# Kernel optimization log

Measured on AMD Instinct MI355X. Metric: run time of the kernel, lower is better.

Reference implementation:

```python
"""Hybrid decoder layer with parallel head groups (Hymba-style), adaLN-conditioned.

Inputs:  x (BATCH, SEQ, D_MODEL) residual stream, c (BATCH, D_MODEL) per-sequence conditioning,
         plus per-layer parameters stacked on a leading DEPTH axis.
Output:  (BATCH, SEQ, D_MODEL).

Per layer:
  mixer sub-layer : adaLN(RMSNorm(x)) -> one combined input projection whose columns are split into
                    [MoBA q | k | v | RG-LRU x-branch | RG-LRU gate-branch];
                    head group A: width-4 causal depthwise conv -> RG-LRU (associative scan) * gelu(gate)
                    head group B: QK-normed NoPE block-sparse attention with learned top-3 block choice
                    each group RMS-normalised, concatenated, one output projection, adaLN gate, residual.
  channel sub-layer: adaLN(RMSNorm(x)) -> up-projection -> width-3 causal depthwise conv -> SiLU-gated
                    product -> down-projection, adaLN gate, residual.
"""
import jax, jax.numpy as jnp
from jax import lax

D_MODEL = 1024
BATCH = 4
SEQ = 8192
DEPTH = 1

ATTN_HEADS = 8
HEAD_DIM = 64
ATTN_WIDTH = ATTN_HEADS * HEAD_DIM
MOBA_BLOCK = 256
MOBA_TOPK = 3
Q_CHUNK = 32
LRU_WIDTH = D_MODEL - ATTN_WIDTH
LRU_HEADS = 8
LRU_HEAD_DIM = LRU_WIDTH // LRU_HEADS
LRU_CONV = 4
LRU_C = 8.0
N_IN = 3 * ATTN_WIDTH + 2 * LRU_WIDTH
D_FF = 2816
FFN_CONV = 3
N_MOD = 6
EPS = 1e-6


def rmsnorm(x, g):
    xf = x.astype(jnp.float32)
    y = xf * lax.rsqrt(jnp.mean(xf * xf, axis=-1, keepdims=True) + EPS)
    return (y * g.astype(jnp.float32)).astype(x.dtype)


def causal_dwconv(x, w, b):
    K = w.shape[0]
    S = x.shape[1]
    xp = jnp.pad(x, ((0, 0), (K - 1, 0), (0, 0)))
    y = xp[:, 0:S] * w[0]
    for j in range(1, K):
        y = y + xp[:, j:j + S] * w[j]
    return y + b


def rg_lru(xb, w_a, b_a, w_x, b_x, lam):
    B, S, _ = xb.shape
    xh = xb.reshape(B, S, LRU_HEADS, LRU_HEAD_DIM)
    r = jax.nn.sigmoid(jnp.einsum('bshi,hij->bshj', xh, w_a).reshape(B, S, LRU_WIDTH) + b_a)
    i = jax.nn.sigmoid(jnp.einsum('bshi,hij->bshj', xh, w_x).reshape(B, S, LRU_WIDTH) + b_x)
    log_a = -LRU_C * r.astype(jnp.float32) * jax.nn.softplus(-lam.astype(jnp.float32))
    a = jnp.exp(log_a)
    u = jnp.sqrt(-jnp.expm1(2.0 * log_a)) * (i * xb).astype(jnp.float32)

    def combine(left, right):
        a1, b1 = left
        a2, b2 = right
        return a1 * a2, a2 * b1 + b2

    _, h = lax.associative_scan(combine, (a, u), axis=1)
    return h.astype(xb.dtype)


def moba_attention(q, k, v):
    B, S, H, Dh = q.shape
    nb = -(-S // MOBA_BLOCK)
    s_pad = nb * MOBA_BLOCK
    pad = ((0, 0), (0, s_pad - S), (0, 0), (0, 0))
    q, k, v = [jnp.pad(t, pad).transpose(0, 2, 1, 3) for t in (q, k, v)]
    k_blk = k.reshape(B, H, nb, MOBA_BLOCK, Dh)
    v_blk = v.reshape(B, H, nb, MOBA_BLOCK, Dh)
    k_mean = jnp.mean(k_blk.astype(jnp.float32), axis=3)
    gate = jnp.einsum('bhsd,bhnd->bhsn', q.astype(jnp.float32), k_mean)
    q_blk_id = jnp.arange(s_pad) // MOBA_BLOCK
    past = jnp.arange(nb)[None, :] < q_blk_id[:, None]
    gate = jnp.where(past, gate, -jnp.inf)
    n_sel = min(MOBA_TOPK, nb)
    top_v, top_i = lax.top_k(gate, n_sel)
    sel_valid = jnp.isfinite(top_v)
    own = jnp.broadcast_to(q_blk_id[None, None, :, None], (B, H, s_pad, 1)).astype(top_i.dtype)
    blk_idx = jnp.concatenate([top_i, own], axis=-1)
    blk_valid = jnp.concatenate([sel_valid, jnp.ones(own.shape, dtype=bool)], axis=-1)

    nc = s_pad // Q_CHUNK

    def to_chunks(t):
        return jnp.moveaxis(t.reshape(B, H, nc, Q_CHUNK, *t.shape[3:]), 2, 0)

    bi = jnp.arange(B)[:, None, None, None]
    hi = jnp.arange(H)[None, :, None, None]
    offs = jnp.arange(MOBA_BLOCK)
    scale = Dh ** -0.5

    def chunk_attn(args):
        c_idx, qc, idx, valid = args
        kg = k_blk[bi, hi, idx]
        vg = v_blk[bi, hi, idx]
        s = jnp.einsum('bhqd,bhqnkd->bhqnk', qc, kg).astype(jnp.float32) * scale
        q_pos = c_idx * Q_CHUNK + jnp.arange(Q_CHUNK)
        k_pos = idx[..., None] * MOBA_BLOCK + offs
        mask = valid[..., None] & (k_pos <= q_pos[:, None, None])
        s = jnp.where(mask, s, -jnp.inf)
        p = jax.nn.softmax(s.reshape(B, H, Q_CHUNK, -1), axis=-1).reshape(s.shape)
        return jnp.einsum('bhqnk,bhqnkd->bhqd', p.astype(vg.dtype), vg)

    out = lax.map(chunk_attn, (jnp.arange(nc), to_chunks(q), to_chunks(blk_idx), to_chunks(blk_valid)))
    out = jnp.moveaxis(out, 0, 2).reshape(B, H, s_pad, Dh)[:, :, :S]
    return out.transpose(0, 2, 1, 3).reshape(B, S, H * Dh)


def setup_inputs(seed: int = 0) -> dict:
    key = jax.random.key(seed)
    ks = jax.random.split(key, 24)
    f32 = jnp.float32
    nrm = lambda k, shape, s: jax.random.normal(k, shape, f32) * s
    gain = lambda k, shape: 1.0 + 0.02 * jax.random.normal(k, shape, f32)
    u = jax.random.uniform(ks[14], (DEPTH, LRU_WIDTH), f32, 0.9, 0.999)
    a_base = u ** (1.0 / LRU_C)
    lru_lambda = jnp.log(a_base) - jnp.log1p(-a_base)
    return {
        "x": jax.random.normal(ks[0], (BATCH, SEQ, D_MODEL), f32),
        "c": jax.random.normal(ks[1], (BATCH, D_MODEL), f32),
        "w_ada": nrm(ks[2], (DEPTH, D_MODEL, N_MOD * D_MODEL), 0.5 * D_MODEL ** -0.5),
        "b_ada": nrm(ks[3], (DEPTH, N_MOD * D_MODEL), 0.02),
        "norm1_g": gain(ks[4], (DEPTH, D_MODEL)),
        "w_in": nrm(ks[5], (DEPTH, D_MODEL, N_IN), D_MODEL ** -0.5),
        "q_norm_g": gain(ks[6], (DEPTH, HEAD_DIM)),
        "k_norm_g": gain(ks[7], (DEPTH, HEAD_DIM)),
        "lru_conv_w": nrm(ks[8], (DEPTH, LRU_CONV, LRU_WIDTH), LRU_CONV ** -0.5),
        "lru_conv_b": nrm(ks[9], (DEPTH, LRU_WIDTH), 0.02),
        "lru_wa": nrm(ks[10], (DEPTH, LRU_HEADS, LRU_HEAD_DIM, LRU_HEAD_DIM), LRU_HEAD_DIM ** -0.5),
        "lru_ba": nrm(ks[11], (DEPTH, LRU_WIDTH), 0.02),
        "lru_wx": nrm(ks[12], (DEPTH, LRU_HEADS, LRU_HEAD_DIM, LRU_HEAD_DIM), LRU_HEAD_DIM ** -0.5),
        "lru_bx": nrm(ks[13], (DEPTH, LRU_WIDTH), 0.02),
        "lru_lambda": lru_lambda,
        "lru_out_g": gain(ks[15], (DEPTH, LRU_WIDTH)),
        "attn_out_g": gain(ks[16], (DEPTH, ATTN_WIDTH)),
        "w_out": nrm(ks[17], (DEPTH, D_MODEL, D_MODEL), D_MODEL ** -0.5),
        "norm2_g": gain(ks[18], (DEPTH, D_MODEL)),
        "w_up": nrm(ks[19], (DEPTH, D_MODEL, 2 * D_FF), D_MODEL ** -0.5),
        "ffn_conv_w": nrm(ks[20], (DEPTH, FFN_CONV, 2 * D_FF), FFN_CONV ** -0.5),
        "ffn_conv_b": nrm(ks[21], (DEPTH, 2 * D_FF), 0.02),
        "w_down": nrm(ks[22], (DEPTH, D_FF, D_MODEL), D_FF ** -0.5),
    }


def reference(x, c, w_ada, b_ada, norm1_g, w_in, q_norm_g, k_norm_g, lru_conv_w, lru_conv_b,
              lru_wa, lru_ba, lru_wx, lru_bx, lru_lambda, lru_out_g, attn_out_g, w_out,
              norm2_g, w_up, ffn_conv_w, ffn_conv_b, w_down):
    B, S, D = x.shape
    for l in range(DEPTH):
        mod = (c @ w_ada[l] + b_ada[l])[:, None, :]
        sh1, sc1, g1, sh2, sc2, g2 = jnp.split(mod, N_MOD, axis=-1)

        h = rmsnorm(x, norm1_g[l]) * (1.0 + sc1) + sh1
        z = h @ w_in[l]
        q, k, v, xr, gr = jnp.split(
            z, [ATTN_WIDTH, 2 * ATTN_WIDTH, 3 * ATTN_WIDTH, 3 * ATTN_WIDTH + LRU_WIDTH], axis=-1)
        q = rmsnorm(q.reshape(B, S, ATTN_HEADS, HEAD_DIM), q_norm_g[l])
        k = rmsnorm(k.reshape(B, S, ATTN_HEADS, HEAD_DIM), k_norm_g[l])
        v = v.reshape(B, S, ATTN_HEADS, HEAD_DIM)
        attn = moba_attention(q, k, v)
        xr = causal_dwconv(xr, lru_conv_w[l], lru_conv_b[l])
        lru = rg_lru(xr, lru_wa[l], lru_ba[l], lru_wx[l], lru_bx[l], lru_lambda[l]) * jax.nn.gelu(gr)
        mix = jnp.concatenate([rmsnorm(lru, lru_out_g[l]), rmsnorm(attn, attn_out_g[l])], axis=-1)
        x = x + g1 * (mix @ w_out[l])

        h2 = rmsnorm(x, norm2_g[l]) * (1.0 + sc2) + sh2
        up = causal_dwconv(h2 @ w_up[l], ffn_conv_w[l], ffn_conv_b[l])
        gate, val = jnp.split(up, 2, axis=-1)
        x = x + g2 * ((jax.nn.silu(gate) * val) @ w_down[l])
    return x
```

## Files before the change

### kernel.hip

```cpp
#include <hip/hip_runtime.h>
#include <cstdio>
#include <cstdint>

#define GAS __attribute__((address_space(1)))
#define LAS __attribute__((address_space(3)))
typedef unsigned short u16;
typedef short s16x8 __attribute__((ext_vector_type(8)));
typedef _Float16 f16x8 __attribute__((ext_vector_type(8)));
typedef __bf16 bf16x8_t __attribute__((ext_vector_type(8)));
typedef float f32x2 __attribute__((ext_vector_type(2)));
typedef float f32x4 __attribute__((ext_vector_type(4)));
typedef float f32x16 __attribute__((ext_vector_type(16)));
typedef unsigned u32x4 __attribute__((ext_vector_type(4)));
typedef unsigned u32x2 __attribute__((ext_vector_type(2)));
typedef GAS unsigned gu32;
#define RLX_AGENT __ATOMIC_RELAXED, __HIP_MEMORY_SCOPE_AGENT

constexpr int D_MODEL = 1024, BATCH = 4, SEQ = 8192, M_TOK = BATCH * SEQ;
constexpr int N_IN = 2560, D_FF = 2816, N_UP = 2 * D_FF, N_MOD = 6 * D_MODEL;
constexpr int NHEAD = 8, HD = 64, AW = 512, NBLK = 32, BLK = 256;
constexpr float EPS = 1e-6f;
constexpr float LOG2E = 1.4426950408889634f;

__device__ __forceinline__ unsigned cvt_pk_bf16(float lo, float hi) { unsigned r; asm volatile("v_cvt_pk_bf16_f32 %0, %1, %2" : "=v"(r) : "v"(lo), "v"(hi)); return r; }
__device__ __forceinline__ unsigned cvt_pk_f16(float lo, float hi) {
    const _Float16 a = (_Float16)lo, b = (_Float16)hi;
    return (unsigned)__builtin_bit_cast(unsigned short, a) | ((unsigned)__builtin_bit_cast(unsigned short, b) << 16);
}
__device__ __forceinline__ float bf_lo(unsigned w) { return __builtin_bit_cast(float, w << 16); }
__device__ __forceinline__ float bf_hi(unsigned w) { return __builtin_bit_cast(float, w & 0xffff0000u); }
__device__ __forceinline__ float sigmoidf_(float v) { return __builtin_amdgcn_rcpf(1.0f + __builtin_amdgcn_exp2f(-v * LOG2E)); }
__device__ __forceinline__ float gelu_tanh(float v) { const float y = 0.7978845608028654f * (v + 0.044715f * v * v * v); return v * sigmoidf_(2.0f * y); }
__device__ __forceinline__ float wave_sum(float v) {
#pragma unroll
    for (int o = 1; o < 64; o <<= 1) v += __shfl_xor(v, o);
    return v;
}

namespace pg8 {
constexpr int BM = 256, BK = 64, HALF = 128, HTB = HALF * BK * 2, STAGE_BYTES = 8 * HTB, NXCD = 8, WGM = 8;
__host__ __device__ __forceinline__ int lds_byte(int r, int c) { const int st = (r >> 4) * 2 + (c >> 5), rr = r & 15, cc = c & 31, ob = rr * 64 + cc * 2; return st * 1024 + (ob ^ (((ob >> 9) & 1) << 5)); }
__host__ __device__ __forceinline__ void stage_rc(int b, int& R, int& C) { const int st = b / 1024, sb = b % 1024, swz = sb ^ (((sb >> 9) & 1) << 5); R = (st >> 1) * 16 + swz / 64; C = (st & 1) * 32 + (swz % 64) / 2; }
__host__ __device__ __forceinline__ int perm32(int rho) { const int n = rho >> 4, i = rho & 15; return 8 * (i >> 2) + 4 * n + (i & 3); }

struct Unit { int pm, pn; };
struct Gemm { const u16* A; const u16* Bt; int M, N, K; };

struct StaticOrder {
    int nM, nN, nwg, G, c;
    __host__ __device__ void init(int M, int N, int G_, int c_) { nM = M / BM; nN = N / BM; nwg = nM * nN; G = G_; c = c_; }
    __host__ __device__ bool next(int i, Unit& u) const {
        const long L = (long)i * G + c; if (L >= nwg) return false;
        int wgid = (int)L; { const int q = nwg / NXCD, r = nwg % NXCD, xcd = wgid % NXCD, off = wgid / NXCD; wgid = (xcd < r ? xcd * (q + 1) : r * (q + 1) + (xcd - r) * q) + off; }
        const int nig = WGM * nN, gid = wgid / nig, fm = gid * WGM, gsz = (nM - fm) < WGM ? (nM - fm) : WGM;
        u.pm = fm + ((wgid % nig) % gsz); u.pn = (wgid % nig) / gsz; return true;
    }
    __device__ __forceinline__ void a_ready(const Unit&) const {}
    __device__ __forceinline__ void done(const Unit&) const {}
};

template <bool F16> __device__ __forceinline__ f32x4 mfma16(s16x8 a, s16x8 b, f32x4 c) {
    if constexpr (F16) return __builtin_amdgcn_mfma_f32_16x16x32_f16(__builtin_bit_cast(f16x8, a), __builtin_bit_cast(f16x8, b), c, 0, 0, 0);
    else return __builtin_amdgcn_mfma_f32_16x16x32_bf16(__builtin_bit_cast(bf16x8_t, a), __builtin_bit_cast(bf16x8_t, b), c, 0, 0, 0);
}

template <class Epi, class Sched, bool ALIGN_EPI, bool SP2, bool F16>
__device__ __forceinline__ void gemm_phase(LAS unsigned char* lds, const Gemm g, const Sched& S, const Epi& E) {
    int tid_ = threadIdx.x; asm volatile("" : "+v"(tid_));
    const int tid = tid_, wid = __builtin_amdgcn_readfirstlane(tid >> 6), lane = tid & 63, wr = wid >> 2, wc = wid & 3, fr = lane & 15, fq = lane >> 4;
    const int K = g.K, nt = K / BK;
    unsigned voffA, voffB;
    { int R, C; stage_rc(tid * 16, R, C); const int Rb = Epi::PERM ? ((R & ~31) + perm32(R & 31)) : R;
        voffA = (unsigned)(R * K + C) * 2u; voffB = (unsigned)(Rb * K + C) * 2u; }
    const unsigned rstep64 = (unsigned)(64 * K * 2);
    const size_t kstep = (size_t)(BK * 2);
    const size_t hstep = (size_t)HALF * K * 2;
    const size_t tstep = 2 * hstep;
    const unsigned ldsw = (unsigned)wid * 1024u;
    const int aoff = lds_byte(wr * 64 + fr, fq * 8), boff = lds_byte(wc * 32 + fr, fq * 8);
#define PG8_SA(b, h) (((b) * 2 + (h)) * HTB)
#define PG8_SB(b, h) ((4 + (b) * 2 + (h)) * HTB)
#define PG8_STAGE(bufoff, gbase, voff) do { _Pragma("unroll") for (int _i = 0; _i < 2; ++_i) \
        __builtin_amdgcn_global_load_lds((const unsigned*)((const char*)(gbase) + _i * rstep64 + (voff)), (LAS unsigned*)(lds + (bufoff) + ldsw + _i * 8192), 16, 0, 0); } while (0)
#define PG8_LDA(dst, b, h) do { _Pragma("unroll") for (int m = 0; m < 4; ++m) _Pragma("unroll") for (int k = 0; k < 2; ++k) dst[m][k] = *(const LAS s16x8*)(lds + PG8_SA(b, h) + aoff + m * 2048 + k * 1024); } while (0)
// ... 183 lines not shown
                    for (int n = 0; n < 2; ++n)
#pragma unroll
                        for (int i = 0; i < 4; ++i) { float v = cs[bj][n][i]; v += __shfl_xor(v, 1); v += __shfl_xor(v, 2); v += __shfl_xor(v, 4); v += __shfl_xor(v, 8);
                            if (fr == 0) atomicAdd(KM + (((size_t)(b * NBLK + blk) * NHEAD + head) * HD + 32 * bj + 8 * fq + 4 * n + i), v); }
            }
        } else if (type == 2) {
            const int hip = (fr >> 2) & 1, ep = 4 * (fr >> 3) + (fr & 3);
#pragma unroll
            for (int ai = 0; ai < 2; ++ai)
#pragma unroll
                for (int m = 0; m < 4; ++m) { const int kw = ai * HALF + wr * 64 + m * 16 + fr;
#pragma unroll
                    for (int bj = 0; bj < 2; ++bj)
#pragma unroll
                        for (int n = 0; n < 2; ++n) { const f32x4 x = acc[ai][bj][m][n]; const unsigned w0 = cvt_pk_bf16(x[0], x[1]), w1 = cvt_pk_bf16(x[2], x[3]);
                            u16* dst = VT + ((size_t)bh * NBLK + blk) * (BLK * HD) + (((((kw >> 5) * 2 + ((kw >> 4) & 1)) * 2 + bj) * 2 + hip) * 32 + 8 * fq + 4 * n) * 8 + ep;
                            dst[0] = (u16)(w0 & 0xffffu); dst[8] = (u16)(w0 >> 16); dst[16] = (u16)(w1 & 0xffffu); dst[24] = (u16)(w1 >> 16); } }
        } else {
            u16* O = type == 3 ? XR : GG;
#pragma unroll
            for (int ai = 0; ai < 2; ++ai)
#pragma unroll
                for (int m = 0; m < 4; ++m) { const int tok = tok0 + ai * HALF + m * 16; u16* rowp = O + (size_t)tok * AW + head * HD + 8 * fq;
#pragma unroll
                    for (int bj = 0; bj < 2; ++bj) { f32x4 v0 = acc[ai][bj][m][0], v1 = acc[ai][bj][m][1];
                        if (type == 4) {
#pragma unroll
                            for (int i = 0; i < 4; ++i) { v0[i] = gelu_tanh(v0[i]); v1[i] = gelu_tanh(v1[i]); } }
                        u32x4 w; w.x = cvt_pk_bf16(v0[0], v0[1]); w.y = cvt_pk_bf16(v0[2], v0[3]); w.z = cvt_pk_bf16(v1[0], v1[1]); w.w = cvt_pk_bf16(v1[2], v1[3]);
                        *(u32x4*)(rowp + 32 * bj) = w; } }
        }
    }
};
}
#ifndef ATT_DUP
#define ATT_DUP 0
#endif

constexpr size_t MiB = 1u << 20;
constexpr size_t WS_CTL = 0;
constexpr size_t WS_KM = 1 * MiB;
constexpr size_t CTL_ZERO_BYTES = 2 * MiB;
constexpr size_t WS_MOD = 2 * MiB;
constexpr size_t WS_WIN = 3 * MiB;
constexpr size_t WS_WO = 8 * MiB;
constexpr size_t WS_WUP = 10 * MiB;
constexpr size_t WS_WDN = 21 * MiB;
constexpr size_t WS_WA = 27 * MiB;
constexpr size_t WS_WX = 27 * MiB + 65536;
constexpr size_t WS_AGG = 28 * MiB;
constexpr size_t WS_SSQL = 29 * MiB;
constexpr size_t WS_SSQA = 30 * MiB;
constexpr size_t WS_H = 32 * MiB;
constexpr size_t WS_QF = 96 * MiB;
constexpr size_t WS_KB = 160 * MiB;
constexpr size_t WS_VT = 192 * MiB;
constexpr size_t WS_XR = 224 * MiB;
constexpr size_t WS_GG = 256 * MiB;
constexpr size_t WS_ATT = 288 * MiB;
constexpr size_t WS_LRU = 320 * MiB;
constexpr size_t WS_MIX = 352 * MiB;
constexpr size_t WS_UPH = 96 * MiB;
constexpr size_t WS_ACT = 272 * MiB;
constexpr size_t WS_END = 448 * MiB;
constexpr int CW_BAR = 4096;

constexpr int RING_BYTES = 131072;
constexpr int MISC_OFF = 160 * 1024 - 256;
constexpr int CLDS_OFF = RING_BYTES + 4096;
constexpr int LDS_BYTES = 160 * 1024;
constexpr int NT = 512, NWAVES = 8;

#define XB_TMO      128
#define XB_XCNT(j)  (256  + 64 * (j))
#define XB_XSUB(j)  (1280 + 64 * (j))
#define XB_XGEN(j)  (2304 + 64 * (j))
#define XB_TOP      3328
#define XB_TOPGEN   3392
#define XCD_BAR_WORDS 3456
#define XB_SPIN_CAP (1u << 18)
__device__ __forceinline__ unsigned xb_ld(unsigned* p)              { return __hip_atomic_load(p, __ATOMIC_RELAXED, __HIP_MEMORY_SCOPE_AGENT); }
__device__ __forceinline__ unsigned xb_add(unsigned* p, unsigned v) { return __hip_atomic_fetch_add(p, v, __ATOMIC_RELAXED, __HIP_MEMORY_SCOPE_AGENT); }
__device__ __forceinline__ unsigned xb_xcc_id() { return (unsigned)__builtin_amdgcn_s_getreg((3 << 11) | 20) & 0xFu; }
#define XB_SPIN(cond, bar) do { unsigned _sp = 0; while (cond) { __builtin_amdgcn_s_sleep(1); \
    if ((++_sp & 255u) == 0u) { if (xb_ld(&(bar)[XB_TMO])) break; if (_sp > XB_SPIN_CAP) { atomicAdd(&(bar)[XB_TMO], 1u); break; } } } } while (0)
struct XcdBarrier { unsigned* bar; unsigned x; volatile LAS unsigned* st; };
__device__ __forceinline__ XcdBarrier xcd_barrier_post(unsigned* bar, volatile LAS unsigned* st) {
    XcdBarrier b; b.bar = bar; b.x = xb_xcc_id(); b.st = st;
    if (threadIdx.x == 0) (void)xb_add(&bar[XB_XCNT(b.x)], 1u);
    return b;
}
__device__ __forceinline__ void xcd_barrier_complete(unsigned* bar, unsigned x, unsigned& nloc, unsigned& nx) {
    const unsigned G = gridDim.x * gridDim.y * gridDim.z;
    unsigned sum, cnt, mine, sp = 0u;
    for (;;) {
        sum = 0u; cnt = 0u; mine = 0u;
#pragma unroll
        for (unsigned j = 0; j < 16; ++j) { const unsigned c = xb_ld(&bar[XB_XCNT(j)]); sum += c; cnt += (c > 0u) ? 1u : 0u; mine = (j == x) ? c : mine; }
        if (sum == G) break;
        __builtin_amdgcn_s_sleep(1);
        if ((++sp & 255u) == 0u) { if (xb_ld(&bar[XB_TMO])) break; if (sp > XB_SPIN_CAP) { atomicAdd(&bar[XB_TMO], 1u); break; } }
// ... 45 lines not shown
    __device__ __forceinline__ const float* lru_conv_w() const { return pa->in[8]; }
    __device__ __forceinline__ const float* lru_conv_b() const { return pa->in[9]; }
    __device__ __forceinline__ const float* lru_wa() const { return pa->in[10]; }
    __device__ __forceinline__ const float* lru_ba() const { return pa->in[11]; }
    __device__ __forceinline__ const float* lru_wx() const { return pa->in[12]; }
    __device__ __forceinline__ const float* lru_bx() const { return pa->in[13]; }
    __device__ __forceinline__ const float* lru_lambda() const { return pa->in[14]; }
    __device__ __forceinline__ const float* lru_out_g() const { return pa->in[15]; }
    __device__ __forceinline__ const float* attn_out_g() const { return pa->in[16]; }
    __device__ __forceinline__ const float* w_out() const { return pa->in[17]; }
    __device__ __forceinline__ const float* norm2_g() const { return pa->in[18]; }
    __device__ __forceinline__ const float* w_up() const { return pa->in[19]; }
    __device__ __forceinline__ const float* ffn_conv_w() const { return pa->in[20]; }
    __device__ __forceinline__ const float* ffn_conv_b() const { return pa->in[21]; }
    __device__ __forceinline__ const float* w_down() const { return pa->in[22]; }
    float* out; unsigned char* ws;
};
#define LDS_WAIT() asm volatile("s_waitcnt lgkmcnt(0)" ::: "memory")

template <int MODE>
__device__ __forceinline__ void p0_transpose_item(const float* W, int K, int N, u16* WT, LAS float* scr, int item, int lane) {
    const int nblk = N / 32, kb = item / nblk, nb = item % nblk, k0 = 64 * kb, n0 = 32 * nb;
#pragma unroll 8
    for (int i = 0; i < 32; ++i) { const int kk = 2 * i + (lane >> 5); scr[kk * 33 + (lane & 31)] = W[(size_t)(k0 + kk) * N + n0 + (lane & 31)]; }
    LDS_WAIT(); asm volatile("" ::: "memory");
    const int c = lane & 7;
#pragma unroll
    for (int j = 0; j < 4; ++j) { const int n = (lane >> 3) + 8 * j; const LAS float* s = scr + (8 * c) * 33 + n;
        u32x4 o;
        if (MODE == 1) { o.x = cvt_pk_f16(s[0 * 33], s[1 * 33]); o.y = cvt_pk_f16(s[2 * 33], s[3 * 33]); o.z = cvt_pk_f16(s[4 * 33], s[5 * 33]); o.w = cvt_pk_f16(s[6 * 33], s[7 * 33]); }
        else { o.x = cvt_pk_bf16(s[0 * 33], s[1 * 33]); o.y = cvt_pk_bf16(s[2 * 33], s[3 * 33]); o.z = cvt_pk_bf16(s[4 * 33], s[5 * 33]); o.w = cvt_pk_bf16(s[6 * 33], s[7 * 33]); }
        int nn = n0 + n;
        if (MODE == 1) nn = (nn & ~255) + 128 * ((nn >> 5) & 1) + 32 * ((nn >> 6) & 3) + (nn & 31);
        *(GAS u32x4*)(WT + (size_t)nn * K + k0 + 8 * c) = o; }
    LDS_WAIT(); asm volatile("" ::: "memory");
}
__device__ __forceinline__ void p0_prologue(Frame& F) {
    unsigned char* wsp = F.ws; asm volatile("" : "+s"(wsp));
    LAS float* cl = (LAS float*)(F.lds + CLDS_OFF);
    for (int i = F.tid; i < BATCH * D_MODEL; i += NT) cl[i] = F.c()[i];
    __syncthreads();
    LAS float* scr = (LAS float*)(F.lds + F.wave * 16384);
    const int gw = F.vcu * NWAVES + F.wave, NGW = F.G * NWAVES;
    constexpr int I_MOD = N_MOD / 64;
    constexpr int I_IN = (D_MODEL / 64) * (N_IN / 32), I_O = (D_MODEL / 64) * (D_MODEL / 32), I_UP = (D_MODEL / 64) * (N_UP / 32), I_DN = (D_FF / 64) * (D_MODEL / 32), I_L = 8 * 2;
    constexpr int NITEMS = I_MOD + I_IN + I_O + I_UP + I_DN + 2 * I_L;
    u16* WinT = (u16*)(wsp + WS_WIN); u16* WoT = (u16*)(wsp + WS_WO); u16* WupT = (u16*)(wsp + WS_WUP); u16* WdT = (u16*)(wsp + WS_WDN);
    u16* WaT = (u16*)(wsp + WS_WA); u16* WxT = (u16*)(wsp + WS_WX);
    float* MOD = (float*)(wsp + WS_MOD);
    for (int it = gw; it < NITEMS; it += NGW) {
        int r = it;
        if (r < I_MOD) {
            const int col = r * 64 + F.lane; float a0 = 0.f, a1 = 0.f, a2 = 0.f, a3 = 0.f;
            const float* wp = F.w_ada() + col;
#pragma unroll 8
            for (int k = 0; k < D_MODEL; ++k) { const float w = wp[(size_t)k * N_MOD];
                a0 += cl[k] * w; a1 += cl[D_MODEL + k] * w; a2 += cl[2 * D_MODEL + k] * w; a3 += cl[3 * D_MODEL + k] * w; }
            const float bb = F.b_ada()[col];
            MOD[col] = a0 + bb; MOD[N_MOD + col] = a1 + bb; MOD[2 * N_MOD + col] = a2 + bb; MOD[3 * N_MOD + col] = a3 + bb;
            continue; }
        r -= I_MOD;
        if (r < I_IN) { p0_transpose_item<1>(F.w_in(), D_MODEL, N_IN, WinT, scr, r, F.lane); continue; } r -= I_IN;
        if (r < I_O) { p0_transpose_item<0>(F.w_out(), D_MODEL, D_MODEL, WoT, scr, r, F.lane); continue; } r -= I_O;
        if (r < I_UP) { p0_transpose_item<0>(F.w_up(), D_MODEL, N_UP, WupT, scr, r, F.lane); continue; } r -= I_UP;
        if (r < I_DN) { p0_transpose_item<0>(F.w_down(), D_FF, D_MODEL, WdT, scr, r, F.lane); continue; } r -= I_DN;
        if (r < I_L) { const int h = r >> 1; p0_transpose_item<0>(F.lru_wa() + h * 4096, 64, 64, WaT + h * 4096, scr, r & 1, F.lane); continue; } r -= I_L;
        { const int h = r >> 1; p0_transpose_item<0>(F.lru_wx() + h * 4096, 64, 64, WxT + h * 4096, scr, r & 1, F.lane); }
    }
}

template <bool F16>
__device__ __forceinline__ void rownorm_phase(Frame& F, const float* X, const float* g, const float* sh, const float* sc, u16* O) {
    const int gw = F.vcu * NWAVES + F.wave, NGW = F.G * NWAVES;
    for (int m = gw; m < M_TOK; m += NGW) {
        const int b = m / SEQ;
        const GAS f32x4* xr = (const GAS f32x4*)(X + (size_t)m * D_MODEL) + F.lane;
        f32x4 v[4]; float s = 0.f;
#pragma unroll
        for (int j = 0; j < 4; ++j) { v[j] = xr[64 * j]; s += (v[j].x * v[j].x + v[j].y * v[j].y) + (v[j].z * v[j].z + v[j].w * v[j].w); }
        const float rstd = 1.0f / sqrtf(wave_sum(s) * (1.0f / D_MODEL) + EPS);
        GAS u32x2* o8 = (GAS u32x2*)(O + (size_t)m * D_MODEL) + F.lane;
#pragma unroll
        for (int j = 0; j < 4; ++j) {
            const int col = 4 * F.lane + 256 * j;
            const f32x4 gv = *(const f32x4*)(g + col), shv = *(const f32x4*)(sh + (size_t)b * N_MOD + col), scv = *(const f32x4*)(sc + (size_t)b * N_MOD + col);
            const f32x4 y = (v[j] * rstd) * gv * (scv + 1.0f) + shv;
            u32x2 w;
            if (F16) { w.x = cvt_pk_f16(y.x, y.y); w.y = cvt_pk_f16(y.z, y.w); } else { w.x = cvt_pk_bf16(y.x, y.y); w.y = cvt_pk_bf16(y.z, y.w); }
            o8[64 * j] = w; }
    }
}

__device__ __forceinline__ int crow(int r, int hi) { return (r & 3) + 8 * (r >> 2) + 4 * hi; }
constexpr int AL_QS = 0, AL_SLOT = 32768, AL_LSL = 131072, AL_LIST = 134144, AL_CNT = 150528, AL_MISC = 150656, AL_KMS = 150912;
__device__ __forceinline__ void attn_tile(const u16* Kp, const u16* Vp, const s16x8 (&qf)[4], int nkt, bool own, int tt, int qidx, int hi, float c1, float c2, f32x16& o0, f32x16& o1, float& lsum) {
#pragma unroll
    for (int r = 0; r < 16; ++r) { o0[r] = 0.f; o1[r] = 0.f; }
// ... 276 lines not shown
    if (!FINAL) { if (hi == 0) {
#pragma unroll
        for (int ct = 0; ct < 2; ++ct) { const int c = hd * HD + 32 * ct + j; *(f32x2*)(AGG + (((size_t)(b * 64 + chunk)) * AW + c) * 2) = (f32x2){arun[ct], carry[ct]}; } } }
}
template <bool FINAL>
__device__ __forceinline__ void lru_phase(Frame& F) {
    for (int it = F.vcu; it < BATCH * 64; it += F.G) { lru_item<FINAL>(F, it >> 6, it & 63); }
}

__device__ __forceinline__ void mix_phase(Frame& F) {
    unsigned char* wsp = F.ws; asm volatile("" : "+s"(wsp));
    const u16* LRU = (const u16*)(wsp + WS_LRU); const u16* ATT = (const u16*)(wsp + WS_ATT);
    const float* SSQL = (const float*)(wsp + WS_SSQL); const float* SSQA = (const float*)(wsp + WS_SSQA); u16* MIX = (u16*)(wsp + WS_MIX);
    const int gw = F.vcu * NWAVES + F.wave, NGW = F.G * NWAVES, lane = F.lane;
    const f32x4 gl0 = *(const f32x4*)(F.lru_out_g() + 8 * lane), gl1 = *(const f32x4*)(F.lru_out_g() + 8 * lane + 4);
    const f32x4 ga0 = *(const f32x4*)(F.attn_out_g() + 8 * lane), ga1 = *(const f32x4*)(F.attn_out_g() + 8 * lane + 4);
    for (int m = gw; m < M_TOK; m += NGW) {
        const f32x4 s0 = *(const GAS f32x4*)(SSQL + (size_t)m * 8), s1 = *(const GAS f32x4*)(SSQL + (size_t)m * 8 + 4);
        const f32x4 t0 = *(const GAS f32x4*)(SSQA + (size_t)m * 8), t1 = *(const GAS f32x4*)(SSQA + (size_t)m * 8 + 4);
        const float ssl = ((s0.x + s0.y) + (s0.z + s0.w)) + ((s1.x + s1.y) + (s1.z + s1.w));
        const float ssa = ((t0.x + t0.y) + (t0.z + t0.w)) + ((t1.x + t1.y) + (t1.z + t1.w));
        const float rl = 1.0f / sqrtf(ssl * (1.0f / AW) + EPS), ra = 1.0f / sqrtf(ssa * (1.0f / AW) + EPS);
        const u32x4 lw = *(const GAS u32x4*)(LRU + (size_t)m * AW + 8 * lane), aw = *(const GAS u32x4*)(ATT + (size_t)m * AW + 8 * lane);
        u32x4 o;
        o.x = cvt_pk_bf16(bf_lo(lw.x) * rl * gl0.x, bf_hi(lw.x) * rl * gl0.y); o.y = cvt_pk_bf16(bf_lo(lw.y) * rl * gl0.z, bf_hi(lw.y) * rl * gl0.w);
        o.z = cvt_pk_bf16(bf_lo(lw.z) * rl * gl1.x, bf_hi(lw.z) * rl * gl1.y); o.w = cvt_pk_bf16(bf_lo(lw.w) * rl * gl1.z, bf_hi(lw.w) * rl * gl1.w);
        *(GAS u32x4*)(MIX + (size_t)m * D_MODEL + 8 * lane) = o;
        o.x = cvt_pk_bf16(bf_lo(aw.x) * ra * ga0.x, bf_hi(aw.x) * ra * ga0.y); o.y = cvt_pk_bf16(bf_lo(aw.y) * ra * ga0.z, bf_hi(aw.y) * ra * ga0.w);
        o.z = cvt_pk_bf16(bf_lo(aw.z) * ra * ga1.x, bf_hi(aw.z) * ra * ga1.y); o.w = cvt_pk_bf16(bf_lo(aw.w) * ra * ga1.z, bf_hi(aw.w) * ra * ga1.w);
        *(GAS u32x4*)(MIX + (size_t)m * D_MODEL + AW + 8 * lane) = o;
    }
}

__device__ __forceinline__ void act_phase(Frame& F, int half) {
    unsigned char* wsp = F.ws; asm volatile("" : "+s"(wsp));
    const u16* UP = (const u16*)(wsp + WS_UPH); u16* ACT = (u16*)(wsp + WS_ACT);
    constexpr int NF8 = D_FF / 8;
    const long total = (long)(M_TOK / 2) * NF8;
    for (long it = (long)F.vcu * NT + F.tid; it < total; it += (long)F.G * NT) {
        const int tl = (int)(it / NF8), f0 = (int)(it % NF8) * 8;
        const int tok = half * (M_TOK / 2) + tl, pos = tok % SEQ;
        float cg[8], cv[8];
        { const f32x4 a = *(const f32x4*)(F.ffn_conv_b() + f0), c = *(const f32x4*)(F.ffn_conv_b() + f0 + 4);
          cg[0] = a.x; cg[1] = a.y; cg[2] = a.z; cg[3] = a.w; cg[4] = c.x; cg[5] = c.y; cg[6] = c.z; cg[7] = c.w; }
        { const f32x4 a = *(const f32x4*)(F.ffn_conv_b() + D_FF + f0), c = *(const f32x4*)(F.ffn_conv_b() + D_FF + f0 + 4);
          cv[0] = a.x; cv[1] = a.y; cv[2] = a.z; cv[3] = a.w; cv[4] = c.x; cv[5] = c.y; cv[6] = c.z; cv[7] = c.w; }
        float sg[8], sv[8];
#pragma unroll
        for (int e = 0; e < 8; ++e) { sg[e] = 0.f; sv[e] = 0.f; }
#pragma unroll
        for (int jj = 0; jj < 3; ++jj) {
            const int p = pos - 2 + jj;
            if (p >= 0) {
                const u32x4 gw = *(const GAS u32x4*)(UP + (size_t)(tl - 2 + jj) * N_UP + f0), vw = *(const GAS u32x4*)(UP + (size_t)(tl - 2 + jj) * N_UP + D_FF + f0);
                const f32x4 wg0 = *(const f32x4*)(F.ffn_conv_w() + (size_t)jj * N_UP + f0), wg1 = *(const f32x4*)(F.ffn_conv_w() + (size_t)jj * N_UP + f0 + 4);
                const f32x4 wv0 = *(const f32x4*)(F.ffn_conv_w() + (size_t)jj * N_UP + D_FF + f0), wv1 = *(const f32x4*)(F.ffn_conv_w() + (size_t)jj * N_UP + D_FF + f0 + 4);
                sg[0] += wg0.x * bf_lo(gw.x); sg[1] += wg0.y * bf_hi(gw.x); sg[2] += wg0.z * bf_lo(gw.y); sg[3] += wg0.w * bf_hi(gw.y);
                sg[4] += wg1.x * bf_lo(gw.z); sg[5] += wg1.y * bf_hi(gw.z); sg[6] += wg1.z * bf_lo(gw.w); sg[7] += wg1.w * bf_hi(gw.w);
                sv[0] += wv0.x * bf_lo(vw.x); sv[1] += wv0.y * bf_hi(vw.x); sv[2] += wv0.z * bf_lo(vw.y); sv[3] += wv0.w * bf_hi(vw.y);
                sv[4] += wv1.x * bf_lo(vw.z); sv[5] += wv1.y * bf_hi(vw.z); sv[6] += wv1.z * bf_lo(vw.w); sv[7] += wv1.w * bf_hi(vw.w);
            }
        }
        float o[8];
#pragma unroll
        for (int e = 0; e < 8; ++e) { const float g = sg[e] + cg[e], v = sv[e] + cv[e]; o[e] = g * sigmoidf_(g) * v; }
        u32x4 w; w.x = cvt_pk_bf16(o[0], o[1]); w.y = cvt_pk_bf16(o[2], o[3]); w.z = cvt_pk_bf16(o[4], o[5]); w.w = cvt_pk_bf16(o[6], o[7]);
        *(GAS u32x4*)(ACT + (size_t)tok * D_FF + f0) = w;
    }
}

constexpr int N_PHASES = 13;
__global__ void __launch_bounds__(NT, 2) hymba_fwd(Args args) {
    extern __shared__ __attribute__((aligned(16))) unsigned char lds_raw[];
    Frame F;
    F.lds = (LAS unsigned char*)lds_raw;
    F.tid = threadIdx.x; F.lane = F.tid & 63; F.wave = __builtin_amdgcn_readfirstlane(F.tid >> 6);
    F.G = gridDim.x; { const int bx = blockIdx.x; F.vcu = (F.G % 8 == 0) ? (bx % 8) * (F.G / 8) + bx / 8 : bx; }
    F.pa = &args;
    F.out = args.out; F.ws = args.ws;
    volatile LAS unsigned* MISC = (volatile LAS unsigned*)(F.lds + MISC_OFF);
    if (F.tid < 32) MISC[F.tid] = 0u;
    __syncthreads();
    const int lo = args.ph_lo, hi = args.ph_hi;
    unsigned* ctl = (unsigned*)(F.ws + WS_CTL);
    XcdBarrier bar; bar.bar = ctl + CW_BAR; bar.x = 0; bar.st = nullptr;
    if (hi - lo > 1) bar = xcd_barrier_post(ctl + CW_BAR, MISC + 8);
#ifndef PHASE_MASK
#define PHASE_MASK 0x1FFF
#endif
#define IN(k) (((PHASE_MASK >> (k)) & 1) && lo <= (k) && (k) < hi)
#ifndef DUP_MASK
#define DUP_MASK 0
#endif
#define REP(k) _Pragma("unroll 1") for (int rep_ = 0; rep_ < 1 + ((DUP_MASK >> (k)) & 1); ++rep_)
#define SEAM(k) do { if (IN(k) && IN((k) + 1)) xcd_barrier(bar); } while (0)
#define MOD ((float*)(wsp + WS_MOD))
#define H ((u16*)(wsp + WS_H))

    if (IN(0)) { unsigned char* wsp = F.ws; asm volatile("" : "+s"(wsp)); { int t_ = threadIdx.x; asm volatile("" : "+v"(t_)); F.tid = t_; F.lane = t_ & 63; F.wave = __builtin_amdgcn_readfirstlane(t_ >> 6); } REP(0) p0_prologue(F); SEAM(0); }
    if (IN(1)) { unsigned char* wsp = F.ws; asm volatile("" : "+s"(wsp)); { int t_ = threadIdx.x; asm volatile("" : "+v"(t_)); F.tid = t_; F.lane = t_ & 63; F.wave = __builtin_amdgcn_readfirstlane(t_ >> 6); } REP(1) rownorm_phase<true>(F, F.x(), F.norm1_g(), MOD + 0, MOD + 1024, H); SEAM(1); }
    if (IN(2)) { unsigned char* wsp = F.ws; asm volatile("" : "+s"(wsp)); { int t_ = threadIdx.x; asm volatile("" : "+v"(t_)); F.tid = t_; F.lane = t_ & 63; F.wave = __builtin_amdgcn_readfirstlane(t_ >> 6); }
        pg8::Gemm g{H, (const u16*)(wsp + WS_WIN), M_TOK, N_IN, D_MODEL}; pg8::StaticOrder S; S.init(M_TOK, N_IN, F.G, (int)blockIdx.x);
        pg8::EpiInProj E{(float*)(wsp + WS_QF), (u16*)(wsp + WS_KB), (u16*)(wsp + WS_VT), (u16*)(wsp + WS_XR), (u16*)(wsp + WS_GG), (float*)(wsp + WS_KM), F.q_norm_g(), F.k_norm_g()};
        REP(2) pg8::gemm_phase<pg8::EpiInProj, pg8::StaticOrder, true, true, true>(F.lds, g, S, E);
        SEAM(2);
    }
    if (IN(3)) { unsigned char* wsp = F.ws; asm volatile("" : "+s"(wsp)); { int t_ = threadIdx.x; asm volatile("" : "+v"(t_)); F.tid = t_; F.lane = t_ & 63; F.wave = __builtin_amdgcn_readfirstlane(t_ >> 6); } REP(3) attn_phase(F); REP(13) lru_phase<false>(F); SEAM(3); }
    if (IN(4)) { unsigned char* wsp = F.ws; asm volatile("" : "+s"(wsp)); { int t_ = threadIdx.x; asm volatile("" : "+v"(t_)); F.tid = t_; F.lane = t_ & 63; F.wave = __builtin_amdgcn_readfirstlane(t_ >> 6); } REP(4) lru_phase<true>(F); SEAM(4); }
    if (IN(5)) { unsigned char* wsp = F.ws; asm volatile("" : "+s"(wsp)); { int t_ = threadIdx.x; asm volatile("" : "+v"(t_)); F.tid = t_; F.lane = t_ & 63; F.wave = __builtin_amdgcn_readfirstlane(t_ >> 6); } REP(5) mix_phase(F); SEAM(5); }
    if (IN(6)) { unsigned char* wsp = F.ws; asm volatile("" : "+s"(wsp)); { int t_ = threadIdx.x; asm volatile("" : "+v"(t_)); F.tid = t_; F.lane = t_ & 63; F.wave = __builtin_amdgcn_readfirstlane(t_ >> 6); }
        pg8::Gemm g{(const u16*)(wsp + WS_MIX), (const u16*)(wsp + WS_WO), M_TOK, D_MODEL, D_MODEL}; pg8::StaticOrder S; S.init(M_TOK, D_MODEL, F.G, (int)blockIdx.x);
        pg8::EpiResid E{F.x(), F.out, MOD + 2048};
        REP(6) pg8::gemm_phase<pg8::EpiResid, pg8::StaticOrder, true, true, false>(F.lds, g, S, E);
        SEAM(6);
    }
    if (IN(7)) { unsigned char* wsp = F.ws; asm volatile("" : "+s"(wsp)); { int t_ = threadIdx.x; asm volatile("" : "+v"(t_)); F.tid = t_; F.lane = t_ & 63; F.wave = __builtin_amdgcn_readfirstlane(t_ >> 6); } REP(7) rownorm_phase<false>(F, F.out, F.norm2_g(), MOD + 3072, MOD + 4096, H); SEAM(7); }
#pragma unroll 1
    for (int half = 0; half < 2; ++half) {
        if (IN(8 + 2 * half)) { unsigned char* wsp = F.ws; asm volatile("" : "+s"(wsp)); { int t_ = threadIdx.x; asm volatile("" : "+v"(t_)); F.tid = t_; F.lane = t_ & 63; F.wave = __builtin_amdgcn_readfirstlane(t_ >> 6); }
            pg8::Gemm g{H + (size_t)half * (M_TOK / 2) * D_MODEL, (const u16*)(wsp + WS_WUP), M_TOK / 2, N_UP, D_MODEL}; pg8::StaticOrder S; S.init(M_TOK / 2, N_UP, F.G, (int)blockIdx.x);
            pg8::EpiBf16 E{(u16*)(wsp + WS_UPH), N_UP};
            REP(8) pg8::gemm_phase<pg8::EpiBf16, pg8::StaticOrder, true, true, false>(F.lds, g, S, E);
            SEAM(8 + 2 * half);
        }
        if (IN(9 + 2 * half)) { unsigned char* wsp = F.ws; asm volatile("" : "+s"(wsp)); { int t_ = threadIdx.x; asm volatile("" : "+v"(t_)); F.tid = t_; F.lane = t_ & 63; F.wave = __builtin_amdgcn_readfirstlane(t_ >> 6); } REP(9) act_phase(F, half); SEAM(9 + 2 * half); }
    }
    if (IN(12)) { unsigned char* wsp = F.ws; asm volatile("" : "+s"(wsp)); { int t_ = threadIdx.x; asm volatile("" : "+v"(t_)); F.tid = t_; F.lane = t_ & 63; F.wave = __builtin_amdgcn_readfirstlane(t_ >> 6); }
        pg8::Gemm g{(const u16*)(wsp + WS_ACT), (const u16*)(wsp + WS_WDN), M_TOK, D_MODEL, D_FF}; pg8::StaticOrder S; S.init(M_TOK, D_MODEL, F.G, (int)blockIdx.x);
        pg8::EpiResid E{F.out, F.out, MOD + 5120};
        pg8::gemm_phase<pg8::EpiResid, pg8::StaticOrder, true, true, false>(F.lds, g, S, E);
    }
    if (hi - lo > 1 && hi == N_PHASES) {
        if (xb_ld(ctl + CW_BAR + XB_TMO) != 0u) { asm volatile("s_waitcnt vmcnt(0)" ::: "memory"); __syncthreads();
            for (size_t i = (size_t)blockIdx.x * NT + F.tid; i < (size_t)M_TOK * D_MODEL; i += (size_t)F.G * NT) F.out[i] = __builtin_nanf(""); }
    }
#undef IN
#undef MOD
#undef H
#undef SEAM
}

#ifndef MK_PER_PHASE
#define MK_PER_PHASE 0
#endif
extern "C" void kernel_launch(void* const* d_in, const int* in_sizes, int n_in, void* d_out, int out_size, void* d_ws, size_t ws_size, hipStream_t stream) {
    static int grid = 0;
    if (grid == 0) {
        if (n_in != 23 || in_sizes[0] != M_TOK * D_MODEL || out_size != M_TOK * D_MODEL || ws_size < WS_END) {
            fprintf(stderr, "kernel_launch: unexpected shapes (n_in %d, in0 %d, out %d, ws %zu); nothing launched\n", n_in, n_in > 0 ? in_sizes[0] : -1, out_size, ws_size); grid = -1; return; }
        int dev = 0, cus = 0;
        if (hipGetDevice(&dev) != hipSuccess || hipDeviceGetAttribute(&cus, hipDeviceAttributeMultiprocessorCount, dev) != hipSuccess) { grid = -1; return; }
        if (hipFuncSetAttribute((const void*)hymba_fwd, hipFuncAttributeMaxDynamicSharedMemorySize, LDS_BYTES) != hipSuccess) { fprintf(stderr, "kernel_launch: hipFuncSetAttribute failed\n"); grid = -1; return; }
        grid = cus;
    }
    if (grid < 0) return;
    (void)hipMemsetAsync((char*)d_ws + WS_CTL, 0, CTL_ZERO_BYTES, stream);
    Args a{};
    for (int i = 0; i < 23; ++i) a.in[i] = (const float*)d_in[i];
    a.out = (float*)d_out; a.ws = (unsigned char*)d_ws;
#if MK_PER_PHASE
    for (int p = 0; p < N_PHASES; ++p) { a.ph_lo = p; a.ph_hi = p + 1; hipLaunchKernelGGL(hymba_fwd, dim3(grid), dim3(NT), LDS_BYTES, stream, a); }
// ... 5 lines not shown
```

Measured before the change: 1.629 ms.

## Fuse FFN causal conv and SiLU gating into up-projection GEMM epilogue

The up-projection GEMM now writes the activated FFN output directly. Its epilogue computes the width-3 causal depthwise conv and the SiLU-gated product in registers using DPP lane shifts and a small LDS exchange between waves. The up-weight columns are permuted so that gate and value columns for the same features land in the same tile. Rows on tile boundaries are stored as fp32 to a raw buffer, and a fixup pass before the down-projection recomputes the first two rows of each 256-row tile. This removes the bf16 up-projection intermediate round trip and the separate activation phases, collapsing the two half-passes into one GEMM. In exchange it adds epilogue complexity and a fixup pass whose ordering and cross-tile dependence rely on the phase seam barrier.

After: 1.420 ms. 12.9% less time.

```diff
diff --git a/kernel.hip b/kernel.hip
--- a/kernel.hip
+++ b/kernel.hip
@@ -48,8 +48,8 @@
 
 struct StaticOrder {
     int nM, nN, nwg, G, c;
-    __host__ __device__ void init(int M, int N, int G_, int c_) { nM = M / BM; nN = N / BM; nwg = nM * nN; G = G_; c = c_; }
-    __host__ __device__ bool next(int i, Unit& u) const {
+    __host__ __device__ __forceinline__ void init(int M, int N, int G_, int c_) { nM = M / BM; nN = N / BM; nwg = nM * nN; G = G_; c = c_; }
+    __host__ __device__ __forceinline__ bool next(int i, Unit& u) const {
         const long L = (long)i * G + c; if (L >= nwg) return false;
         int wgid = (int)L; { const int q = nwg / NXCD, r = nwg % NXCD, xcd = wgid % NXCD, off = wgid / NXCD; wgid = (xcd < r ? xcd * (q + 1) : r * (q + 1) + (xcd - r) * q) + off; }
         const int nig = WGM * nN, gid = wgid / nig, fm = gid * WGM, gsz = (nM - fm) < WGM ? (nM - fm) : WGM;
@@ -299,6 +299,84 @@
         }
     }
 };
+
+__device__ __forceinline__ float dpp_f(float old, float x, int ctrl) {
+    return 0.f; }
+#define DPPF(old, x, ctrl) __builtin_bit_cast(float, __builtin_amdgcn_update_dpp(__builtin_bit_cast(int, (float)(old)), __builtin_bit_cast(int, (float)(x)), (ctrl), 0xf, 0xf, false))
+struct EpiFFN {
+    static constexpr bool PERM = true;
+    u16* ACT; float* RAW; const float* cw; const float* cb; LAS float* XB;
+    __device__ __forceinline__ void operator()(const f32x4 (&acc)[2][2][4][2], const Unit& u, int wr, int wc, int fr, int fq) const {
+        const int f0 = u.pn * 128 + wc * 32 + 8 * fq;
+        if (fr >= 14) {
+#pragma unroll
+            for (int ai = 0; ai < 2; ++ai)
+#pragma unroll
+                for (int bj = 0; bj < 2; ++bj)
+#pragma unroll
+                    for (int n = 0; n < 2; ++n) *(LAS f32x4*)(XB + (((((ai * 2 + wr) * 4 + wc) * 2 + (fr - 14)) * 4 + fq) * 16 + (bj * 2 + n) * 4)) = acc[ai][bj][3][n];
+        }
+        if (wr == 1 && fr >= 14) {
+#pragma unroll
+            for (int bj = 0; bj < 2; ++bj)
+#pragma unroll
+                for (int n = 0; n < 2; ++n) *(f32x4*)(RAW + ((size_t)u.pm * 4 + 2 + (fr - 14)) * N_UP + bj * D_FF + f0 + 4 * n) = acc[1][bj][3][n];
+        }
+        if (wr == 0 && fr < 2) {
+#pragma unroll
+            for (int bj = 0; bj < 2; ++bj)
+#pragma unroll
+                for (int n = 0; n < 2; ++n) *(f32x4*)(RAW + ((size_t)u.pm * 4 + fr) * N_UP + bj * D_FF + f0 + 4 * n) = acc[0][bj][0][n];
+        }
+        asm volatile("s_waitcnt lgkmcnt(0)" ::: "memory"); __builtin_amdgcn_s_barrier(); asm volatile("" ::: "memory");
+        unsigned pk[2][4][2][2];
+#pragma unroll
+        for (int n = 0; n < 2; ++n) {
+            const f32x4 wg0 = *(const f32x4*)(cw + f0 + 4 * n), wg1 = *(const f32x4*)(cw + N_UP + f0 + 4 * n), wg2 = *(const f32x4*)(cw + 2 * N_UP + f0 + 4 * n), bg = *(const f32x4*)(cb + f0 + 4 * n);
+            const f32x4 wv0 = *(const f32x4*)(cw + D_FF + f0 + 4 * n), wv1 = *(const f32x4*)(cw + N_UP + D_FF + f0 + 4 * n), wv2 = *(const f32x4*)(cw + 2 * N_UP + D_FF + f0 + 4 * n), bv = *(const f32x4*)(cb + D_FF + f0 + 4 * n);
+#pragma unroll
+            for (int ai = 0; ai < 2; ++ai) {
+                const bool hasprev = (wr == 1) || (ai == 1);
+                const int src = (wr == 1) ? (ai * 2 + 0) : ((ai - 1) * 2 + 1);
+                f32x4 t1g = (f32x4){0.f, 0.f, 0.f, 0.f}, t2g = t1g, t1v = t1g, t2v = t1g;
+                if (hasprev) {
+                    const LAS float* xb1 = XB + ((((src * 4 + wc) * 2 + 1) * 4 + fq) * 16);
+                    const LAS float* xb2 = XB + ((((src * 4 + wc) * 2 + (fr == 0 ? 0 : 1)) * 4 + fq) * 16);
+                    t1g = *(const LAS f32x4*)(xb1 + (0 * 2 + n) * 4); t1v = *(const LAS f32x4*)(xb1 + (1 * 2 + n) * 4);
+                    t2g = *(const LAS f32x4*)(xb2 + (0 * 2 + n) * 4); t2v = *(const LAS f32x4*)(xb2 + (1 * 2 + n) * 4);
+                }
+#pragma unroll
+                for (int m = 0; m < 4; ++m) {
+                    const f32x4 xg = acc[ai][0][m][n], xv = acc[ai][1][m][n];
+                    if (m > 0) {
+                        const f32x4 pg = acc[ai][0][m - 1][n], pv = acc[ai][1][m - 1][n];
+#pragma unroll
+                        for (int i = 0; i < 4; ++i) { t1g[i] = DPPF(0.f, pg[i], 0x121); t2g[i] = DPPF(0.f, pg[i], 0x122); t1v[i] = DPPF(0.f, pv[i], 0x121); t2v[i] = DPPF(0.f, pv[i], 0x122); }
+                    }
+                    float o[4];
+#pragma unroll
+                    for (int i = 0; i < 4; ++i) {
+                        const float g1 = DPPF(t1g[i], xg[i], 0x111), g2 = DPPF(t2g[i], xg[i], 0x112);
+                        const float v1 = DPPF(t1v[i], xv[i], 0x111), v2 = DPPF(t2v[i], xv[i], 0x112);
+                        const float cg = ((wg0[i] * g2 + wg1[i] * g1) + wg2[i] * xg[i]) + bg[i];
+                        const float cv = ((wv0[i] * v2 + wv1[i] * v1) + wv2[i] * xv[i]) + bv[i];
+                        o[i] = cg * sigmoidf_(cg) * cv;
+                    }
+                    pk[ai][m][n][0] = cvt_pk_bf16(o[0], o[1]); pk[ai][m][n][1] = cvt_pk_bf16(o[2], o[3]);
+                }
+            }
+        }
+#pragma unroll
+        for (int ai = 0; ai < 2; ++ai)
+#pragma unroll
+            for (int m = 0; m < 4; ++m) {
+                const int row = u.pm * BM + ai * HALF + wr * 64 + m * 16 + fr;
+                if (!(ai == 0 && m == 0 && wr == 0 && fr < 2)) {
+                    u32x4 w; w.x = pk[ai][m][0][0]; w.y = pk[ai][m][0][1]; w.z = pk[ai][m][1][0]; w.w = pk[ai][m][1][1];
+                    *(u32x4*)(ACT + (size_t)row * D_FF + f0) = w; }
+            }
+    }
+};
 }
 #ifndef ATT_DUP
 #define ATT_DUP 0
@@ -327,13 +405,14 @@
 constexpr size_t WS_ATT = 288 * MiB;
 constexpr size_t WS_LRU = 320 * MiB;
 constexpr size_t WS_MIX = 352 * MiB;
-constexpr size_t WS_UPH = 96 * MiB;
+constexpr size_t WS_RAW = 96 * MiB;
 constexpr size_t WS_ACT = 272 * MiB;
 constexpr size_t WS_END = 448 * MiB;
 constexpr int CW_BAR = 4096;
 
 constexpr int RING_BYTES = 131072;
 constexpr int MISC_OFF = 160 * 1024 - 256;
+constexpr int XB_OFF = RING_BYTES;
 constexpr int CLDS_OFF = RING_BYTES + 4096;
 constexpr int LDS_BYTES = 160 * 1024;
 constexpr int NT = 512, NWAVES = 8;
@@ -445,6 +524,7 @@
         else { o.x = cvt_pk_bf16(s[0 * 33], s[1 * 33]); o.y = cvt_pk_bf16(s[2 * 33], s[3 * 33]); o.z = cvt_pk_bf16(s[4 * 33], s[5 * 33]); o.w = cvt_pk_bf16(s[6 * 33], s[7 * 33]); }
         int nn = n0 + n;
         if (MODE == 1) nn = (nn & ~255) + 128 * ((nn >> 5) & 1) + 32 * ((nn >> 6) & 3) + (nn & 31);
+        if (MODE == 2) { const int bj = nn >= D_FF ? 1 : 0, f = nn - bj * D_FF; nn = 256 * (f >> 7) + 128 * bj + (f & 127); }
         *(GAS u32x4*)(WT + (size_t)nn * K + k0 + 8 * c) = o; }
     LDS_WAIT(); asm volatile("" ::: "memory");
 }
@@ -475,7 +555,7 @@
         r -= I_MOD;
         if (r < I_IN) { p0_transpose_item<1>(F.w_in(), D_MODEL, N_IN, WinT, scr, r, F.lane); continue; } r -= I_IN;
         if (r < I_O) { p0_transpose_item<0>(F.w_out(), D_MODEL, D_MODEL, WoT, scr, r, F.lane); continue; } r -= I_O;
-        if (r < I_UP) { p0_transpose_item<0>(F.w_up(), D_MODEL, N_UP, WupT, scr, r, F.lane); continue; } r -= I_UP;
+        if (r < I_UP) { p0_transpose_item<2>(F.w_up(), D_MODEL, N_UP, WupT, scr, r, F.lane); continue; } r -= I_UP;
         if (r < I_DN) { p0_transpose_item<0>(F.w_down(), D_FF, D_MODEL, WdT, scr, r, F.lane); continue; } r -= I_DN;
         if (r < I_L) { const int h = r >> 1; p0_transpose_item<0>(F.lru_wa() + h * 4096, 64, 64, WaT + h * 4096, scr, r & 1, F.lane); continue; } r -= I_L;
         { const int h = r >> 1; p0_transpose_item<0>(F.lru_wx() + h * 4096, 64, 64, WxT + h * 4096, scr, r & 1, F.lane); }
@@ -818,44 +898,28 @@
     }
 }
 
-__device__ __forceinline__ void act_phase(Frame& F, int half) {
-    unsigned char* wsp = F.ws; asm volatile("" : "+s"(wsp));
-    const u16* UP = (const u16*)(wsp + WS_UPH); u16* ACT = (u16*)(wsp + WS_ACT);
-    constexpr int NF8 = D_FF / 8;
-    const long total = (long)(M_TOK / 2) * NF8;
-    for (long it = (long)F.vcu * NT + F.tid; it < total; it += (long)F.G * NT) {
-        const int tl = (int)(it / NF8), f0 = (int)(it % NF8) * 8;
-        const int tok = half * (M_TOK / 2) + tl, pos = tok % SEQ;
-        float cg[8], cv[8];
-        { const f32x4 a = *(const f32x4*)(F.ffn_conv_b() + f0), c = *(const f32x4*)(F.ffn_conv_b() + f0 + 4);
-          cg[0] = a.x; cg[1] = a.y; cg[2] = a.z; cg[3] = a.w; cg[4] = c.x; cg[5] = c.y; cg[6] = c.z; cg[7] = c.w; }
-        { const f32x4 a = *(const f32x4*)(F.ffn_conv_b() + D_FF + f0), c = *(const f32x4*)(F.ffn_conv_b() + D_FF + f0 + 4);
-          cv[0] = a.x; cv[1] = a.y; cv[2] = a.z; cv[3] = a.w; cv[4] = c.x; cv[5] = c.y; cv[6] = c.z; cv[7] = c.w; }
-        float sg[8], sv[8];
-#pragma unroll
-        for (int e = 0; e < 8; ++e) { sg[e] = 0.f; sv[e] = 0.f; }
-#pragma unroll
-        for (int jj = 0; jj < 3; ++jj) {
-            const int p = pos - 2 + jj;
-            if (p >= 0) {
-                const u32x4 gw = *(const GAS u32x4*)(UP + (size_t)(tl - 2 + jj) * N_UP + f0), vw = *(const GAS u32x4*)(UP + (size_t)(tl - 2 + jj) * N_UP + D_FF + f0);
-                const f32x4 wg0 = *(const f32x4*)(F.ffn_conv_w() + (size_t)jj * N_UP + f0), wg1 = *(const f32x4*)(F.ffn_conv_w() + (size_t)jj * N_UP + f0 + 4);
-                const f32x4 wv0 = *(const f32x4*)(F.ffn_conv_w() + (size_t)jj * N_UP + D_FF + f0), wv1 = *(const f32x4*)(F.ffn_conv_w() + (size_t)jj * N_UP + D_FF + f0 + 4);
-                sg[0] += wg0.x * bf_lo(gw.x); sg[1] += wg0.y * bf_hi(gw.x); sg[2] += wg0.z * bf_lo(gw.y); sg[3] += wg0.w * bf_hi(gw.y);
-                sg[4] += wg1.x * bf_lo(gw.z); sg[5] += wg1.y * bf_hi(gw.z); sg[6] += wg1.z * bf_lo(gw.w); sg[7] += wg1.w * bf_hi(gw.w);
-                sv[0] += wv0.x * bf_lo(vw.x); sv[1] += wv0.y * bf_hi(vw.x); sv[2] += wv0.z * bf_lo(vw.y); sv[3] += wv0.w * bf_hi(vw.y);
-                sv[4] += wv1.x * bf_lo(vw.z); sv[5] += wv1.y * bf_hi(vw.z); sv[6] += wv1.z * bf_lo(vw.w); sv[7] += wv1.w * bf_hi(vw.w);
-            }
-        }
-        float o[8];
-#pragma unroll
-        for (int e = 0; e < 8; ++e) { const float g = sg[e] + cg[e], v = sv[e] + cv[e]; o[e] = g * sigmoidf_(g) * v; }
-        u32x4 w; w.x = cvt_pk_bf16(o[0], o[1]); w.y = cvt_pk_bf16(o[2], o[3]); w.z = cvt_pk_bf16(o[4], o[5]); w.w = cvt_pk_bf16(o[6], o[7]);
-        *(GAS u32x4*)(ACT + (size_t)tok * D_FF + f0) = w;
-    }
-}
-
-constexpr int N_PHASES = 13;
+__device__ __forceinline__ void ffn_fixup(Frame& F, unsigned char* wsp, int pm) {
+    const float* RAW = (const float*)(wsp + WS_RAW); u16* ACT = (u16*)(wsp + WS_ACT);
+    const float* cw = F.ffn_conv_w(); const float* cb = F.ffn_conv_b();
+    const bool first = (pm % NBLK) == 0;
+    for (int f = F.tid; f < D_FF; f += NT) {
+        float xg[4], xv[4];
+        xg[0] = first ? 0.f : RAW[((size_t)(pm - 1) * 4 + 2) * N_UP + f]; xg[1] = first ? 0.f : RAW[((size_t)(pm - 1) * 4 + 3) * N_UP + f];
+        xv[0] = first ? 0.f : RAW[((size_t)(pm - 1) * 4 + 2) * N_UP + D_FF + f]; xv[1] = first ? 0.f : RAW[((size_t)(pm - 1) * 4 + 3) * N_UP + D_FF + f];
+        xg[2] = RAW[((size_t)pm * 4 + 0) * N_UP + f]; xg[3] = RAW[((size_t)pm * 4 + 1) * N_UP + f];
+        xv[2] = RAW[((size_t)pm * 4 + 0) * N_UP + D_FF + f]; xv[3] = RAW[((size_t)pm * 4 + 1) * N_UP + D_FF + f];
+        const float wg0 = cw[f], wg1 = cw[N_UP + f], wg2 = cw[2 * N_UP + f], bg = cb[f];
+        const float wv0 = cw[D_FF + f], wv1 = cw[N_UP + D_FF + f], wv2 = cw[2 * N_UP + D_FF + f], bv = cb[D_FF + f];
+#pragma unroll
+        for (int r = 0; r < 2; ++r) {
+            const float cg = ((wg0 * xg[r] + wg1 * xg[r + 1]) + wg2 * xg[r + 2]) + bg;
+            const float cv = ((wv0 * xv[r] + wv1 * xv[r + 1]) + wv2 * xv[r + 2]) + bv;
+            ACT[((size_t)pm * 256 + r) * D_FF + f] = (u16)(cvt_pk_bf16(cg * sigmoidf_(cg) * cv, 0.f) & 0xffffu);
+        }
+    }
+}
+
+constexpr int N_PHASES = 10;
 __global__ void __launch_bounds__(NT, 2) hymba_fwd(Args args) {
     extern __shared__ __attribute__((aligned(16))) unsigned char lds_raw[];
     Frame F;
@@ -872,7 +936,7 @@
     XcdBarrier bar; bar.bar = ctl + CW_BAR; bar.x = 0; bar.st = nullptr;
     if (hi - lo > 1) bar = xcd_barrier_post(ctl + CW_BAR, MISC + 8);
 #ifndef PHASE_MASK
-#define PHASE_MASK 0x1FFF
+#define PHASE_MASK 0x3FF
 #endif
 #define IN(k) (((PHASE_MASK >> (k)) & 1) && lo <= (k) && (k) < hi)
 #ifndef DUP_MASK
@@ -901,18 +965,17 @@
         SEAM(6);
     }
     if (IN(7)) { unsigned char* wsp = F.ws; asm volatile("" : "+s"(wsp)); { int t_ = threadIdx.x; asm volatile("" : "+v"(t_)); F.tid = t_; F.lane = t_ & 63; F.wave = __builtin_amdgcn_readfirstlane(t_ >> 6); } REP(7) rownorm_phase<false>(F, F.out, F.norm2_g(), MOD + 3072, MOD + 4096, H); SEAM(7); }
-#pragma unroll 1
-    for (int half = 0; half < 2; ++half) {
-        if (IN(8 + 2 * half)) { unsigned char* wsp = F.ws; asm volatile("" : "+s"(wsp)); { int t_ = threadIdx.x; asm volatile("" : "+v"(t_)); F.tid = t_; F.lane = t_ & 63; F.wave = __builtin_amdgcn_readfirstlane(t_ >> 6); }
-            pg8::Gemm g{H + (size_t)half * (M_TOK / 2) * D_MODEL, (const u16*)(wsp + WS_WUP), M_TOK / 2, N_UP, D_MODEL}; pg8::StaticOrder S; S.init(M_TOK / 2, N_UP, F.G, (int)blockIdx.x);
-            pg8::EpiBf16 E{(u16*)(wsp + WS_UPH), N_UP};
-            REP(8) pg8::gemm_phase<pg8::EpiBf16, pg8::StaticOrder, true, true, false>(F.lds, g, S, E);
-            SEAM(8 + 2 * half);
-        }
-        if (IN(9 + 2 * half)) { unsigned char* wsp = F.ws; asm volatile("" : "+s"(wsp)); { int t_ = threadIdx.x; asm volatile("" : "+v"(t_)); F.tid = t_; F.lane = t_ & 63; F.wave = __builtin_amdgcn_readfirstlane(t_ >> 6); } REP(9) act_phase(F, half); SEAM(9 + 2 * half); }
-    }
-    if (IN(12)) { unsigned char* wsp = F.ws; asm volatile("" : "+s"(wsp)); { int t_ = threadIdx.x; asm volatile("" : "+v"(t_)); F.tid = t_; F.lane = t_ & 63; F.wave = __builtin_amdgcn_readfirstlane(t_ >> 6); }
+    if (IN(8)) { unsigned char* wsp = F.ws; asm volatile("" : "+s"(wsp)); { int t_ = threadIdx.x; asm volatile("" : "+v"(t_)); F.tid = t_; F.lane = t_ & 63; F.wave = __builtin_amdgcn_readfirstlane(t_ >> 6); }
+        pg8::Gemm g{H, (const u16*)(wsp + WS_WUP), M_TOK, N_UP, D_MODEL}; pg8::StaticOrder S; S.init(M_TOK, N_UP, F.G, (int)blockIdx.x);
+        pg8::EpiFFN E{(u16*)(wsp + WS_ACT), (float*)(wsp + WS_RAW), F.ffn_conv_w(), F.ffn_conv_b(), (LAS float*)(F.lds + XB_OFF)};
+        pg8::gemm_phase<pg8::EpiFFN, pg8::StaticOrder, true, true, false>(F.lds, g, S, E);
+        SEAM(8);
+    }
+    if (IN(9)) { unsigned char* wsp = F.ws; asm volatile("" : "+s"(wsp)); { int t_ = threadIdx.x; asm volatile("" : "+v"(t_)); F.tid = t_; F.lane = t_ & 63; F.wave = __builtin_amdgcn_readfirstlane(t_ >> 6); }
         pg8::Gemm g{(const u16*)(wsp + WS_ACT), (const u16*)(wsp + WS_WDN), M_TOK, D_MODEL, D_FF}; pg8::StaticOrder S; S.init(M_TOK, D_MODEL, F.G, (int)blockIdx.x);
+        { pg8::Unit u0, u1; int pm0 = -1; if (S.next(0, u0)) { pm0 = u0.pm; ffn_fixup(F, wsp, pm0); } if (S.next(1, u1) && u1.pm != pm0) ffn_fixup(F, wsp, u1.pm);
+          for (int i = 2; ; ++i) { pg8::Unit ux; if (!S.next(i, ux)) break; ffn_fixup(F, wsp, ux.pm); }
+          asm volatile("s_waitcnt vmcnt(0)" ::: "memory"); __syncthreads(); }
         pg8::EpiResid E{F.out, F.out, MOD + 5120};
         pg8::gemm_phase<pg8::EpiResid, pg8::StaticOrder, true, true, false>(F.lds, g, S, E);
     }
```
